# Performance work log

Hardware: AMD Instinct MI355X
Metric: run time of the kernel (lower is better)

The kernel has to match this reference:

```python
"""Hybrid decoder trunk: 4 interleaved layers alternating two causal token mixers.

Layer i uses mixer (i mod 2): even layers = widened short gated convolution mixer (LFM2 style),
odd layers = widened dilated sliding-window attention (LongNet mixture of dilations) with QK-norm
and a T5 relative-position bias table shared by all attention layers. Each layer is a single
pre-RMSNorm residual sub-layer whose branch carries a Mamba-style SiLU gate path.

Inputs:  x (BATCH, SEQ, D_MODEL) float32 plus per-layer weights (see setup_inputs).
Output:  (BATCH, SEQ, D_MODEL) residual stream after DEPTH layers.
"""
import math
import jax, jax.numpy as jnp
from jax import lax

D_MODEL = 1024
BATCH = 4
SEQ = 4096
DEPTH = 4

N_MIXERS = 2
CONV_EXPAND = 2
CONV_WIDTH = D_MODEL * CONV_EXPAND
CONV_K = 3
HEAD_DIM = 64
HEADS_PER_GROUP = D_MODEL // HEAD_DIM
DILATED_GROUPS = ((128, 1), (512, 4), (2048, 16))
N_GROUPS = len(DILATED_GROUPS)
ATTN_WIDTH = HEADS_PER_GROUP * HEAD_DIM
QKV_COLS = N_GROUPS * 3 * ATTN_WIDTH
BLOCK = 128
N_BUCKETS = 32
MAX_DISTANCE = 2048
EPS = 1e-6
N_CONV_LAYERS = (DEPTH + 1) // 2
N_ATTN_LAYERS = DEPTH // 2


def rms_norm(x, g):
    xf = x.astype(jnp.float32)
    y = xf * lax.rsqrt(jnp.mean(xf * xf, axis=-1, keepdims=True) + EPS)
    return (y * g.astype(jnp.float32)).astype(x.dtype)


def t5_bucket(dist):
    """Causal T5 bucket of a non-negative token distance (int32)."""
    max_exact = N_BUCKETS // 2
    d = jnp.maximum(dist, 1).astype(jnp.float32)
    large = max_exact + (jnp.log(d / max_exact) / math.log(MAX_DISTANCE / max_exact)
                         * (N_BUCKETS - max_exact)).astype(jnp.int32)
    large = jnp.minimum(large, N_BUCKETS - 1)
    return jnp.where(dist < max_exact, dist, large)


def short_conv_mixer(h, w_in, w_conv, w_out):
    """y = W_out( silu(z) * B * conv3(C * u) ), causal depthwise width-3 conv.
    h: (B,S,D); w_in: (D, 4*E); w_conv: (K, E); w_out: (E, D)."""
    S = h.shape[1]
    proj = h @ w_in
    b_gate, c_gate, u, z = jnp.split(proj, 4, axis=-1)
    v = c_gate * u
    vp = jnp.pad(v, ((0, 0), (CONV_K - 1, 0), (0, 0)))
    conv = sum(w_conv[k] * vp[:, k:k + S] for k in range(CONV_K))
    y = b_gate * conv * jax.nn.silu(z)
    return y @ w_out


def dilated_group_attention(q, k, v, bias_tab, window, dilation):
    """Causal dilated sliding-window attention for one head group.
    Query t attends to keys t - dilation*j, j = 0..window/dilation, gathered by stride:
    the sequence is split into `dilation` residue classes, each a dense sub-sequence on which
    the pattern is a causal local window, evaluated with banded 128-query blocks.
    q,k,v: (B,S,H,Dh); bias_tab: (N_BUCKETS, H).
    Returns out (B,S,H,Dh) and log softmax denominator lse (B,S,H) in float32."""
    B, S, H, Dh = q.shape
    L = S // dilation
    nb = -(-L // BLOCK)
    Lp = nb * BLOCK
    span = window // dilation

    def to_sub(t):
        t = t.reshape(B, L, dilation, H, Dh).transpose(0, 2, 3, 1, 4)
        t = jnp.pad(t, ((0, 0), (0, 0), (0, 0), (0, Lp - L), (0, 0)))
        return t.reshape(B, dilation, H, nb, BLOCK, Dh)

    def band(t):
        prev = jnp.pad(t, ((0, 0), (0, 0), (0, 0), (1, 0), (0, 0), (0, 0)))[:, :, :, :-1]
        return jnp.concatenate([prev, t], axis=4)

    qs = to_sub(q)
    kb = band(to_sub(k))
    vb = band(to_sub(v))
    logits = jnp.einsum('brhnqd,brhnkd->brhnqk', qs, kb).astype(jnp.float32) * (HEAD_DIM ** -0.5)

    a = jnp.arange(BLOCK)[:, None]
    kk = jnp.arange(2 * BLOCK)[None, :]
    step = BLOCK + a - kk
    blk = jnp.arange(nb)[:, None, None]
    key_pos = (blk - 1) * BLOCK + kk[None]
    valid = (step >= 0) & (step <= span) & (key_pos >= 0)
    bucket = t5_bucket(jnp.clip(step, 0, span) * dilation)
    bias = bias_tab.astype(jnp.float32)[bucket].transpose(2, 0, 1)[:, None]

    logits = jnp.where(valid, logits + bias, -jnp.inf)
    lse = jax.nn.logsumexp(logits, axis=-1)
    probs = jnp.exp(logits - lse[..., None])
    out = jnp.einsum('brhnqk,brhnkd->brhnqd', probs.astype(v.dtype), vb)

    out = out.reshape(B, dilation, H, Lp, Dh)[:, :, :, :L]
    out = out.transpose(0, 3, 1, 2, 4).reshape(B, S, H, Dh)
    lse = lse.reshape(B, dilation, H, Lp)[:, :, :, :L]
    lse = lse.transpose(0, 3, 1, 2).reshape(B, S, H)
    return out, lse


def dilated_attention_mixer(h, w_in, q_gain, k_gain, w_out, rel_bias):
    """Single combined projection -> 3 dilation groups (q,k,v each) + SiLU gate path.
    Group outputs of the same head slot are merged weighted by their softmax denominators.
    h: (B,S,D); w_in: (D, QKV_COLS + ATTN_WIDTH); q_gain/k_gain: (G, Dh);
    w_out: (ATTN_WIDTH, D); rel_bias: (N_BUCKETS, G*H)."""
    B, S, _ = h.shape
    proj = h @ w_in
    qkv = proj[..., :QKV_COLS].reshape(B, S, N_GROUPS, 3, HEADS_PER_GROUP, HEAD_DIM)
    z = proj[..., QKV_COLS:]
    outs, lses = [], []
    for g, (window, dilation) in enumerate(DILATED_GROUPS):
        q = rms_norm(qkv[:, :, g, 0], q_gain[g])
        k = rms_norm(qkv[:, :, g, 1], k_gain[g])
        bias_g = rel_bias[:, g * HEADS_PER_GROUP:(g + 1) * HEADS_PER_GROUP]
        o, l = dilated_group_attention(q, k, qkv[:, :, g, 2], bias_g, window, dilation)
        outs.append(o)
        lses.append(l)
    alpha = jax.nn.softmax(jnp.stack(lses, axis=0), axis=0)
    o = jnp.sum(alpha[..., None] * jnp.stack(outs, axis=0).astype(jnp.float32), axis=0)
    y = o.reshape(B, S, ATTN_WIDTH).astype(h.dtype) * jax.nn.silu(z)
    return y @ w_out


def setup_inputs(seed: int = 0) -> dict:
    key = jax.random.key(seed)
    ks = jax.random.split(key, 12)
    f32 = jnp.float32
    nc, na = N_CONV_LAYERS, N_ATTN_LAYERS
    x = jax.random.normal(ks[0], (BATCH, SEQ, D_MODEL), f32)
    conv_norm = 1.0 + 0.1 * jax.random.normal(ks[1], (nc, D_MODEL), f32)
    conv_w_in = jax.random.normal(ks[2], (nc, D_MODEL, 4 * CONV_WIDTH), f32) * D_MODEL ** -0.5
    conv_w = jax.random.normal(ks[3], (nc, CONV_K, CONV_WIDTH), f32) * CONV_K ** -0.5
    conv_w_out = jax.random.normal(ks[4], (nc, CONV_WIDTH, D_MODEL), f32) * CONV_WIDTH ** -0.5
    attn_norm = 1.0 + 0.1 * jax.random.normal(ks[5], (na, D_MODEL), f32)
    attn_w_in = jax.random.normal(ks[6], (na, D_MODEL, QKV_COLS + ATTN_WIDTH), f32) * D_MODEL ** -0.5
    attn_q_gain = 1.0 + 0.1 * jax.random.normal(ks[7], (na, N_GROUPS, HEAD_DIM), f32)
    attn_k_gain = 1.0 + 0.1 * jax.random.normal(ks[8], (na, N_GROUPS, HEAD_DIM), f32)
    attn_w_out = jax.random.normal(ks[9], (na, ATTN_WIDTH, D_MODEL), f32) * ATTN_WIDTH ** -0.5
    rel_bias = 0.5 * jax.random.normal(ks[10], (N_BUCKETS, N_GROUPS * HEADS_PER_GROUP), f32)
    return {"x": x, "conv_norm": conv_norm, "conv_w_in": conv_w_in, "conv_w": conv_w,
            "conv_w_out": conv_w_out, "attn_norm": attn_norm, "attn_w_in": attn_w_in,
            "attn_q_gain": attn_q_gain, "attn_k_gain": attn_k_gain, "attn_w_out": attn_w_out,
            "rel_bias": rel_bias}


def reference(x, conv_norm, conv_w_in, conv_w, conv_w_out, attn_norm, attn_w_in,
              attn_q_gain, attn_k_gain, attn_w_out, rel_bias):
    for i in range(DEPTH):
        j = i // N_MIXERS
        if i % N_MIXERS == 0:
            h = rms_norm(x, conv_norm[j])
            x = x + short_conv_mixer(h, conv_w_in[j], conv_w[j], conv_w_out[j])
        else:
            h = rms_norm(x, attn_norm[j])
            x = x + dilated_attention_mixer(h, attn_w_in[j], attn_q_gain[j], attn_k_gain[j],
                                            attn_w_out[j], rel_bias)
    return x
```

## Files before the change

kernel.hip:

```cpp
#include <hip/hip_runtime.h>
#include <cstdio>
#include <cstdint>
#include <cmath>
#define MK_PER_PHASE 0
#define OPT_C1 1
#define OPT_RES 1
#define OPT_A1 1
#define OPT_A3 1
#define OPT_A2 1
namespace pg8 {
#define PG8_LAS __attribute__((address_space(3)))
typedef unsigned short bf16_t;
typedef short bf16x8 __attribute__((ext_vector_type(8)));
typedef float f32x4 __attribute__((ext_vector_type(4)));
typedef unsigned u32x4 __attribute__((ext_vector_type(4)));
constexpr int BM = 256, BK = 64, HALF = 128, HTB = HALF * BK * 2  , STAGE_BYTES = 8 * HTB, NXCD = 8, WGM = 8;

__host__ __device__ __forceinline__ int lds_byte(int r, int c) { const int st = (r >> 4) * 2 + (c >> 5), rr = r & 15, cc = c & 31, ob = rr * 64 + cc * 2; return st * 1024 + (ob ^ (((ob >> 9) & 1) << 5)); }
__host__ __device__ __forceinline__ void stage_rc(int b, int& R, int& C) { const int st = b / 1024, sb = b % 1024, swz = sb ^ (((sb >> 9) & 1) << 5); R = (st >> 1) * 16 + swz / 64; C = (st & 1) * 32 + (swz % 64) / 2; }
__host__ __device__ __forceinline__ int perm32(int rho) { const int n = rho >> 4, i = rho & 15; return 8 * (i >> 2) + 4 * n + (i & 3); }

struct Unit { int pm, pn; };
struct Gemm { const bf16_t* A; const bf16_t* Bt; int M, N, K; };

struct StaticOrder {
    int nM, nN, nwg, G, c;
    __host__ __device__ void init(int M, int N, int G_, int c_) { nM = M / BM; nN = N / BM; nwg = nM * nN; G = G_; c = c_; }
    __host__ __device__ bool next(int i, Unit& u) const {
        const long L = (long)i * G + c; if (L >= nwg) return false;
        int wgid = (int)L; { const int q = nwg / NXCD, r = nwg % NXCD, xcd = wgid % NXCD, off = wgid / NXCD; wgid = (xcd < r ? xcd * (q + 1) : r * (q + 1) + (xcd - r) * q) + off; }
        const int nig = WGM * nN, gid = wgid / nig, fm = gid * WGM, gsz = (nM - fm) < WGM ? (nM - fm) : WGM;
        u.pm = fm + ((wgid % nig) % gsz); u.pn = (wgid % nig) / gsz; return true;
    }
    __device__ __forceinline__ void a_ready(const Unit&) const {}
    __device__ __forceinline__ void done(const Unit&) const {}
};

__device__ __forceinline__ unsigned cvt_pk_bf16(float lo, float hi) { unsigned r; asm volatile("v_cvt_pk_bf16_f32 %0, %1, %2" : "=v"(r) : "v"(lo), "v"(hi)); return r; }
typedef float f32x2 __attribute__((ext_vector_type(2)));

template <class Epi, class Sched, bool ALIGN_EPI = false, bool SP2 = false>
__device__ __forceinline__ void gemm_phase(PG8_LAS unsigned char* lds, const Gemm g, const Sched& S, const Epi& E) {
    const int tid = threadIdx.x, wid = __builtin_amdgcn_readfirstlane(tid >> 6), lane = tid & 63, wr = wid >> 2, wc = wid & 3, fr = lane & 15, fq = lane >> 4;
    const int K = g.K, nt = K / BK;
    unsigned voffA[2], voffB[2];
#pragma unroll
    for (int i = 0; i < 2; ++i) { int R, C; stage_rc(tid * 16 + i * 8192, R, C); const int Rb = Epi::PERM ? ((R & ~31) + perm32(R & 31)) : R;
        voffA[i] = (unsigned)(R * K + C) * 2u; voffB[i] = (unsigned)(Rb * K + C) * 2u; }
    const size_t kstep = (size_t)(BK * 2);
    const size_t hstep = (size_t)HALF * K * 2;
    const size_t tstep = 2 * hstep;
    const unsigned ldsw = (unsigned)wid * 1024u;
    const int aoff = lds_byte(wr * 64 + fr, fq * 8), boff = lds_byte(wc * 32 + fr, fq * 8);
#define PG8_SA(b, h) (((b) * 2 + (h)) * HTB)
#define PG8_SB(b, h) ((4 + (b) * 2 + (h)) * HTB)
#define PG8_STAGE(bufoff, gbase, voff) do { _Pragma("unroll") for (int _i = 0; _i < 2; ++_i) \
        __builtin_amdgcn_global_load_lds((const unsigned*)((const char*)(gbase) + (voff)[_i]), (PG8_LAS unsigned*)(lds + (bufoff) + ldsw + _i * 8192), 16, 0, 0); } while (0)
#define PG8_LDA(dst, b, h) do { _Pragma("unroll") for (int m = 0; m < 4; ++m) _Pragma("unroll") for (int k = 0; k < 2; ++k) dst[m][k] = *(const PG8_LAS bf16x8*)(lds + PG8_SA(b, h) + aoff + m * 2048 + k * 1024); } while (0)
#define PG8_LDB(dst, b, h) do { _Pragma("unroll") for (int n = 0; n < 2; ++n) _Pragma("unroll") for (int k = 0; k < 2; ++k) dst[n][k] = *(const PG8_LAS bf16x8*)(lds + PG8_SB(b, h) + boff + n * 2048 + k * 1024); } while (0)
#define PG8_MMA(ai, bj, At, Bt) do { __builtin_amdgcn_s_setprio(1); _Pragma("unroll") for (int m = 0; m < 4; ++m) _Pragma("unroll") for (int n = 0; n < 2; ++n) _Pragma("unroll") for (int k = 0; k < 2; ++k) \
        acc[ai][bj][m][n] = __builtin_amdgcn_mfma_f32_16x16x32_bf16(Bt[n][k], At[m][k], acc[ai][bj][m][n], 0, 0, 0); __builtin_amdgcn_s_setprio(0); } while (0)
#define PG8_WAIT_V(n) asm volatile("s_waitcnt vmcnt(" #n ")" ::: "memory")
// ... 62 lines not shown
            PG8_BAR; PG8_WAIT_L(0); PG8_MMA(1, 0, At, B0); PG8_BAR; PG8_SCHED;
            PG8_STAGE(PG8_SB(1, 1), b3 + hstep, voffB);
            PG8_WAIT_V(6); PG8_BAR; PG8_MMA(1, 1, At, B1); PG8_BAR;
            }
        }
        if constexpr (ALIGN_EPI) { if (wr == 0) PG8_BAR; }
        if constexpr (!Epi::AFTER_DRAIN) { E(acc, cur, wr, wc, fr, fq); if constexpr (Epi::DUP) { asm volatile("" ::: "memory"); E(acc, cur, wr, wc, fr, fq); } S.done(cur); }
        if (!has_next) break;
#pragma unroll
        for (int a = 0; a < 2; ++a)
#pragma unroll
            for (int b = 0; b < 2; ++b)
#pragma unroll
                for (int m = 0; m < 4; ++m)
#pragma unroll
                    for (int n = 0; n < 2; ++n) acc[a][b][m][n] = (f32x4){0.f, 0.f, 0.f, 0.f};
        cur = nxt; cA = nA; cB = nB; ++ui;
        if constexpr (ALIGN_EPI) { if (wr == 1) PG8_BAR; }
    }
    PG8_WAIT_V(0);
    if constexpr (!ALIGN_EPI) { if (wr == 0) PG8_BAR; }
    PG8_BAR;
    if constexpr (Epi::AFTER_DRAIN) { E.fused(acc, cur, wr, wc, fr, fq, lds, wid, lane); S.done(cur); }
#undef PG8_SA
#undef PG8_SB
#undef PG8_STAGE
#undef PG8_LDA
#undef PG8_LDB
#undef PG8_MMA
#undef PG8_WAIT_V
#undef PG8_WAIT_L
#undef PG8_BAR
#undef PG8_SCHED
}
}

constexpr int BATCH = 4, SEQ = 4096, DM = 1024, MROWS = BATCH * SEQ;
constexpr int CE = 2048, CN = 4 * CE;
constexpr int NH = 16, HD = 64, NG = 3, QKVC = 9216, AN = 10240;
constexpr float EPS = 1e-6f, LOG2E = 1.4426950408889634f, QSCALE = 0.125f * LOG2E;
constexpr int NPHASE = 23;

constexpr size_t MiB = 1u << 20;
constexpr size_t WS_CTL = 0, CTL_ZERO_BYTES = 1 * MiB;
constexpr size_t WS_SSQ = 1 * MiB;
constexpr size_t WS_W1 = 2 * MiB, WS_W2 = 34 * MiB, WS_W3 = 42 * MiB, WS_W4 = 82 * MiB;
constexpr size_t WS_LSE = 86 * MiB;
constexpr size_t WS_BIAS = 89 * MiB;
constexpr size_t WS_XB = 90 * MiB;
constexpr size_t WS_CV = 122 * MiB, WS_CG = 186 * MiB;
constexpr size_t WS_QO = 122 * MiB;
constexpr size_t WS_K = 218 * MiB, WS_V = 250 * MiB, WS_Y = WS_K;
constexpr size_t WS_END = 282 * MiB;
constexpr int CW_TMO = 0, CW_BAR = 4096;

#define GAS __attribute__((address_space(1)))
#define LAS __attribute__((address_space(3)))
typedef unsigned short bf16;
typedef unsigned v4u __attribute__((ext_vector_type(4)));
typedef unsigned v2u __attribute__((ext_vector_type(2)));
typedef float f32x4 __attribute__((ext_vector_type(4)));
typedef short bf16x8 __attribute__((ext_vector_type(8)));
typedef GAS unsigned gu32;
#define RLX_AGENT __ATOMIC_RELAXED, __HIP_MEMORY_SCOPE_AGENT
#define LDS_WAIT() asm volatile("s_waitcnt lgkmcnt(0)" ::: "memory")
#define VM_WAIT() asm volatile("s_waitcnt vmcnt(0)" ::: "memory")
__device__ __forceinline__ unsigned f2bf(float f) { unsigned u = __builtin_bit_cast(unsigned, f); return (u + 0x7fffu + ((u >> 16) & 1u)) >> 16; }
typedef float f32x2_t __attribute__((ext_vector_type(2))); typedef __bf16 bf16x2_t __attribute__((ext_vector_type(2)));
__device__ __forceinline__ unsigned pk2(float lo, float hi) { f32x2_t v = {lo, hi}; bf16x2_t b = __builtin_convertvector(v, bf16x2_t); return __builtin_bit_cast(unsigned, b); }
__device__ __forceinline__ float bf2f(unsigned h) { return __builtin_bit_cast(float, h << 16); }
__device__ __forceinline__ float bflo(unsigned w) { return __builtin_bit_cast(float, w << 16); }
__device__ __forceinline__ float bfhi(unsigned w) { return __builtin_bit_cast(float, w & 0xffff0000u); }
__device__ __forceinline__ float sigmoidf_(float z) { return __builtin_amdgcn_rcpf(1.0f + __builtin_amdgcn_exp2f(-z * LOG2E)); }
__device__ __forceinline__ float row_rs(const float* ssq, int row) {
    const f32x4* p = (const f32x4*)(ssq + (size_t)row * 16);
    const f32x4 s = (p[0] + p[1]) + (p[2] + p[3]);
    return 1.0f / sqrtf(((s.x + s.y) + (s.z + s.w)) * (1.0f / DM) + EPS);
}
__device__ __forceinline__ float wave_sum(float v) {
#pragma unroll
    for (int o = 1; o < 64; o <<= 1) v += __shfl_xor(v, o);
    return v;
}
__device__ __forceinline__ int t5_bucket(int d) {
    if (d < 16) return d;
    int b = 15;
    b += (d >= 16); b += (d >= 22); b += (d >= 30); b += (d >= 40); b += (d >= 54); b += (d >= 73); b += (d >= 99); b += (d >= 134);
    b += (d >= 182); b += (d >= 246); b += (d >= 332); b += (d >= 450); b += (d >= 609); b += (d >= 825); b += (d >= 1117); b += (d >= 1513);
    return b;
}

#define XB_TMO      128
#define XB_XCNT(j)  (256  + 64 * (j))
#define XB_XSUB(j)  (1280 + 64 * (j))
#define XB_XGEN(j)  (2304 + 64 * (j))
#define XB_TOP      3328
#define XB_TOPGEN   3392
#define XCD_BAR_WORDS 3456
#define XB_SPIN_CAP (1u << 18)

__device__ __forceinline__ unsigned xb_ld(unsigned* p)              { return __hip_atomic_load(p, __ATOMIC_RELAXED, __HIP_MEMORY_SCOPE_AGENT); }
__device__ __forceinline__ unsigned xb_add(unsigned* p, unsigned v) { return __hip_atomic_fetch_add(p, v, __ATOMIC_RELAXED, __HIP_MEMORY_SCOPE_AGENT); }
__device__ __forceinline__ unsigned xb_xcc_id() { return (unsigned)__builtin_amdgcn_s_getreg((3 << 11) | 20) & 0xFu; }
#define XB_SPIN(cond, bar) do { unsigned _sp = 0; while (cond) { __builtin_amdgcn_s_sleep(1); \
    if ((++_sp & 255u) == 0u) { if (xb_ld(&(bar)[XB_TMO])) break; if (_sp > XB_SPIN_CAP) { atomicAdd(&(bar)[XB_TMO], 1u); break; } } } } while (0)

// ... 40 lines not shown
            else XB_SPIN(xb_ld(&bar[XB_TOPGEN]) == tg, bar);
            __builtin_amdgcn_fence(__ATOMIC_ACQUIRE, "agent");
            xb_add(&bar[XB_XGEN(b.x)], 1u);
            asm volatile("s_waitcnt vmcnt(0)" ::: "memory");
        } else {
            XB_SPIN(xb_ld(&bar[XB_XGEN(b.x)]) == gen, bar);
            __builtin_amdgcn_fence(__ATOMIC_ACQUIRE, "agent");
            asm volatile("s_waitcnt vmcnt(0)" ::: "memory");
        }
    }
    __syncthreads();
}

#ifndef DUP_EPI
#define DUP_EPI 0
#endif
namespace epi {
using pg8::Unit; using pg8::bf16_t;

__device__ __forceinline__ void rows_rs(const float* ssq, int row0  , int fq, float (&rs)[2][4]) {
    f32x4 pp[2][4];
#pragma unroll
    for (int ai = 0; ai < 2; ++ai)
#pragma unroll
        for (int m = 0; m < 4; ++m) pp[ai][m] = *(const f32x4*)(ssq + (size_t)(row0 + ai * 128 + m * 16) * 16 + 4 * fq);
#pragma unroll
    for (int ai = 0; ai < 2; ++ai)
#pragma unroll
        for (int m = 0; m < 4; ++m) { float t = (pp[ai][m][0] + pp[ai][m][1]) + (pp[ai][m][2] + pp[ai][m][3]); t += __shfl_xor(t, 16); t += __shfl_xor(t, 32); rs[ai][m] = __builtin_amdgcn_rsqf(t * (1.0f / DM) + EPS); }
}
struct ConvIn {
    static constexpr bool PERM = false, AFTER_DRAIN = false, DUP = (DUP_EPI != 0);
    const float* ssq; bf16_t* V; bf16_t* G;
    __device__ __forceinline__ void operator()(const f32x4 (&acc)[2][2][4][2], const Unit& u, int wr, int wc, int fr, int fq) const {
        const int ch0 = u.pn * 64 + wc * 16 + 4 * fq;
        float rsv[2][4]; rows_rs(ssq, u.pm * 256 + wr * 64 + fr, fq, rsv);
#pragma unroll
        for (int ai = 0; ai < 2; ++ai)
#pragma unroll
            for (int m = 0; m < 4; ++m) {
                const int row = u.pm * 256 + ai * 128 + wr * 64 + m * 16 + fr;
                const float rs = rsv[ai][m];
                const f32x4 b = acc[ai][0][m][0] * rs, c = acc[ai][0][m][1] * rs, uu = acc[ai][1][m][0] * rs, z = acc[ai][1][m][1] * rs;
                const f32x4 v = c * uu;
                f32x4 g;
#pragma unroll
                for (int i = 0; i < 4; ++i) g[i] = b[i] * z[i] * sigmoidf_(z[i]);
                v2u wv, wg; wv.x = pk2(v[0], v[1]); wv.y = pk2(v[2], v[3]); wg.x = pk2(g[0], g[1]); wg.y = pk2(g[2], g[3]);
                *(v2u*)(V + (size_t)row * CE + ch0) = wv;
                *(v2u*)(G + (size_t)row * CE + ch0) = wg;
            }
    }
};
struct Resid {
    static constexpr bool PERM = false, AFTER_DRAIN = false, DUP = false;
    const float* xin; float* xout; bf16_t* xb; float* ssq;
    __device__ __forceinline__ void operator()(const f32x4 (&acc)[2][2][4][2], const Unit& u, int wr, int wc, int fr, int fq) const {
        const int col0 = u.pn * 256 + wc * 32 + 4 * fq;
        const size_t off0 = (size_t)(u.pm * 256 + wr * 64 + fr) * DM + col0;
        f32x4 pre[4][2][2];
#pragma unroll
        for (int i = 0; i < 4; ++i)
#pragma unroll
            for (int bj = 0; bj < 2; ++bj)
#pragma unroll
                for (int n = 0; n < 2; ++n) pre[i][bj][n] = *(const f32x4*)(xin + off0 + (size_t)(16 * i) * DM + bj * 128 + n * 16);
#pragma unroll
        for (int i = 0; i < 8; ++i) {
            const int ai = i >> 2, m = i & 3;
            const size_t off = off0 + (size_t)(ai * 128 + m * 16) * DM;
            float ss = 0.f; f32x4 xn[2][2];
#pragma unroll
            for (int bj = 0; bj < 2; ++bj)
#pragma unroll
                for (int n = 0; n < 2; ++n) { xn[bj][n] = pre[i & 3][bj][n] + acc[ai][bj][m][n]; const f32x4 t = xn[bj][n]; ss += (t[0] * t[0] + t[1] * t[1]) + (t[2] * t[2] + t[3] * t[3]); }
            if (i < 4) {
#pragma unroll
                for (int bj = 0; bj < 2; ++bj)
#pragma unroll
                    for (int n = 0; n < 2; ++n) pre[i & 3][bj][n] = *(const f32x4*)(xin + off + (size_t)128 * DM + bj * 128 + n * 16);
            }
#pragma unroll
            for (int bj = 0; bj < 2; ++bj)
#pragma unroll
                for (int n = 0; n < 2; ++n) {
                    *(f32x4*)(xout + off + bj * 128 + n * 16) = xn[bj][n];
                    v2u w; w.x = pk2(xn[bj][n][0], xn[bj][n][1]); w.y = pk2(xn[bj][n][2], xn[bj][n][3]);
                    *(v2u*)(xb + off + bj * 128 + n * 16) = w;
                }
            ss += __shfl_xor(ss, 16); ss += __shfl_xor(ss, 32);
            if (fq == 0) ssq[(size_t)(u.pm * 256 + ai * 128 + wr * 64 + m * 16 + fr) * 16 + u.pn * 4 + wc] = ss;
        }
    }
};
struct QKV {
    static constexpr bool PERM = true, AFTER_DRAIN = false, DUP = (DUP_EPI != 0);
    const float* ssq; bf16_t* Q; bf16_t* K; bf16_t* Vv; const float* qg; const float* kg;
    __device__ __forceinline__ void operator()(const f32x4 (&acc)[2][2][4][2], const Unit& u, int wr, int wc, int fr, int fq) const {
        const int which = u.pn >> 2, h = (u.pn & 3) * 4 + wc;
        bf16_t* base = Q + (ptrdiff_t)(which == 1) * (K - Q) + (ptrdiff_t)(which == 2) * (Vv - Q);
        const float* gp = qg + (ptrdiff_t)(which == 1) * (kg - qg); const float gsc = which == 0 ? QSCALE : 1.0f; const bool nrm = which < 2;
        const f32x4 g00 = *(const f32x4*)(gp + 8 * fq), g01 = *(const f32x4*)(gp + 8 * fq + 4), g10 = *(const f32x4*)(gp + 32 + 8 * fq), g11 = *(const f32x4*)(gp + 32 + 8 * fq + 4);
        float rsv[2][4]; rows_rs(ssq, u.pm * 256 + wr * 64 + fr, fq, rsv);
#pragma unroll
        for (int ai = 0; ai < 2; ++ai)
#pragma unroll
// ... 217 lines not shown
    constexpr int I1 = (DM / 64) * (CN / 64), I2 = (CE / 64) * (DM / 64), I3 = (DM / 64) * (AN / 64), I4 = (DM / 64) * (DM / 64), IL = I1 + I2 + I3 + I4;
    for (int it = gw; it < 2 * IL; it += NGW) {
        const int j = it / IL; int r = it % IL;
        if (r < I1) { p0_transpose_item<1>(P.conv_w_in + (size_t)j * DM * CN, DM, CN, P.conv_norm + j * DM, W1 + (size_t)j * CN * DM, scr, r, lane); continue; } r -= I1;
        if (r < I2) { p0_transpose_item<0>(P.conv_w_out + (size_t)j * CE * DM, CE, DM, nullptr, W2 + (size_t)j * DM * CE, scr, r, lane); continue; } r -= I2;
        if (r < I3) { p0_transpose_item<3>(P.attn_w_in + (size_t)j * DM * AN, DM, AN, P.attn_norm + j * DM, W3 + (size_t)j * AN * DM, scr, r, lane); continue; } r -= I3;
        p0_transpose_item<0>(P.attn_w_out + (size_t)j * DM * DM, DM, DM, nullptr, W4 + (size_t)j * DM * DM, scr, r, lane);
    }
    bf16* XB = (bf16*)(P.ws + WS_XB); float* SSQ = (float*)(P.ws + WS_SSQ);
    for (int m = 2 * gw; m < MROWS; m += 2 * NGW) {
        const GAS f32x4* xr = (const GAS f32x4*)(P.x + (size_t)m * DM) + lane;
        GAS v2u* o8 = (GAS v2u*)(XB + (size_t)m * DM) + lane;
        f32x4 v[8];
#pragma unroll
        for (int jj = 0; jj < 8; ++jj) v[jj] = xr[64 * jj];
        float s0 = 0.f, s1 = 0.f;
#pragma unroll
        for (int jj = 0; jj < 8; ++jj) { const f32x4 t = v[jj]; const float q = (t.x * t.x + t.y * t.y) + (t.z * t.z + t.w * t.w); if (jj < 4) s0 += q; else s1 += q;
            v2u w; w.x = pk2(t.x, t.y); w.y = pk2(t.z, t.w); o8[64 * jj] = w; }
        s0 = wave_sum(s0); s1 = wave_sum(s1);
        if (lane < 32) SSQ[(size_t)m * 16 + lane] = lane == 0 ? s0 : (lane == 16 ? s1 : 0.f);
    }
    float* BT = (float*)(P.ws + WS_BIAS);
    for (int i = vcu * 512 + tid; i < NG * NH * 132; i += G * 512) {
        const int g = i / (NH * 132), r = i % (NH * 132), h = r / 132, st = r % 132;
        const int dil = g == 0 ? 1 : (g == 1 ? 4 : 16);
        BT[i] = st <= 128 ? P.rel_bias[t5_bucket(st * dil) * (NG * NH) + g * NH + h] * LOG2E : 0.f;
    }
}
template <bool WRAP> __device__ __forceinline__ void conv_pass(const bf16* V, const bf16* GY, bf16* OUT, const float* cw  , int gtid, int gthreads) {
    for (int idx = gtid; idx < MROWS * (CE / 8); idx += gthreads) {
        const int row = idx / (CE / 8), e0 = (idx % (CE / 8)) * 8, t = row & (SEQ - 1);
        const size_t o = (size_t)row * CE + e0;
        const v4u g = *(const v4u*)(GY + o), v2 = *(const v4u*)(V + o);
        v4u v1 = (v4u){0u, 0u, 0u, 0u}, v0 = (v4u){0u, 0u, 0u, 0u};
        if (t >= 1) v1 = *(const v4u*)(V + o - CE);
        if (t >= 2) v0 = *(const v4u*)(V + o - 2 * CE);
        float w0[8], w1[8], w2[8];
#pragma unroll
        for (int c = 0; c < 2; ++c) { const f32x4 a = *(const f32x4*)(cw + e0 + 4 * c), b = *(const f32x4*)(cw + CE + e0 + 4 * c), d = *(const f32x4*)(cw + 2 * CE + e0 + 4 * c);
#pragma unroll
            for (int i = 0; i < 4; ++i) { w0[4 * c + i] = a[i]; w1[4 * c + i] = b[i]; w2[4 * c + i] = d[i]; } }
        float y[8];
#pragma unroll
        for (int i = 0; i < 4; ++i) {
            y[2 * i] = bflo(g[i]) * (w0[2 * i] * bflo(v0[i]) + w1[2 * i] * bflo(v1[i]) + w2[2 * i] * bflo(v2[i]));
            y[2 * i + 1] = bfhi(g[i]) * (w0[2 * i + 1] * bfhi(v0[i]) + w1[2 * i + 1] * bfhi(v1[i]) + w2[2 * i + 1] * bfhi(v2[i]));
        }
        v4u w; w.x = pk2(y[0], y[1]); w.y = pk2(y[2], y[3]); w.z = pk2(y[4], y[5]); w.w = pk2(y[6], y[7]);
        *(v4u*)(OUT + (WRAP ? (o & (size_t)(16 * 1024 * 1024 - 1)) : o)) = w;
    }
}

namespace attn {
typedef float f32x16 __attribute__((ext_vector_type(16)));
typedef short s16x4 __attribute__((ext_vector_type(4)));
typedef short v4i16_t __attribute__((ext_vector_type(4)));
constexpr int L_K = 0, L_V = 49152, L_B = 98304, L_O = 118784, L_END = 151552, L_WS = 151552 + 256;
static_assert(L_O + 8 * 4096 == L_END && L_B + 5 * 4096 == L_O, "attention LDS map");
__device__ __forceinline__ int crow(int r, int hi) { return (r & 3) + 8 * (r >> 2) + 4 * hi; }
__device__ __forceinline__ s16x4 vtr(LAS const unsigned char* p) { return __builtin_bit_cast(s16x4, __builtin_amdgcn_ds_read_tr16_b64_v4i16((LAS v4i16_t*)p)); }
__device__ __forceinline__ float swapmax(float m) { auto rr = __builtin_amdgcn_permlane32_swap(__float_as_uint(m), __float_as_uint(m), false, false); return fmaxf(__uint_as_float(rr[0]), __uint_as_float(rr[1])); }
__device__ __forceinline__ float swapsum(float m) { auto rr = __builtin_amdgcn_permlane32_swap(__float_as_uint(m), __float_as_uint(m), false, false); return __uint_as_float(rr[0]) + __uint_as_float(rr[1]); }

#define ATT_BAR() asm volatile("s_waitcnt lgkmcnt(0)\n\ts_barrier" ::: "memory")
__device__ __forceinline__ void glds16(const void* gsrc, unsigned lds_dst) { unsigned keep;
    asm volatile("s_mov_b32 %0, m0\n\ts_mov_b32 m0, %2\n\ts_nop 0\n\tglobal_load_lds_dwordx4 %1, off\n\ts_mov_b32 m0, %0" : "=&s"(keep) : "v"(gsrc), "s"(lds_dst) : "memory"); }
template <int DIL> struct Job {
    int bh, c, n0, h; size_t rowb;
    __device__ __forceinline__ void decode(int id) { constexpr int CPC = (SEQ / DIL) / 256; bh = id >> 4; const int sub = id & 15; c = sub / CPC; n0 = (sub % CPC) * 256; h = bh & 15; rowb = (size_t)(bh >> 4) * SEQ; }
};
template <int DIL, bool ISV> __device__ __forceinline__ void issue_kv(LAS unsigned char* lds, const bf16* src, const Job<DIL>& J, int w, int lane) {
#pragma unroll
    for (int i = 0; i < 6; ++i) {
        const int kb = w * 6 + i, row = kb * 8 + (lane >> 3), pc = lane & 7;
        int pos = J.n0 - 128 + row; pos = pos < 0 ? 0 : pos;
        const size_t ro = (J.rowb + (size_t)pos * DIL + J.c) * DM + J.h * HD;
        const int sw = ISV ? ((((pc >> 2) ^ ((row >> 1) & 1)) * 32) + (pc & 3) * 8) : ((pc ^ ((row >> 1) & 7)) * 8);
        glds16(src + ro + sw, (unsigned)__builtin_amdgcn_readfirstlane((int)((unsigned)(uintptr_t)lds + (ISV ? L_V : L_K) + kb * 1024)));
    }
}
__device__ __forceinline__ void ld16_asm(bf16x8& dst, const bf16* p) { asm volatile("global_load_dwordx4 %0, %1, off" : "=v"(dst) : "v"(p) : "memory"); }

template <int DIL> __device__ __forceinline__ void phase(LAS unsigned char* lds, const bf16* QO, bf16* OUT, const bf16* Kg, const bf16* Vg, const float* biasT  , float* lse  , int vcu, int G) {
    const int tid = threadIdx.x, lane = tid & 63, r32 = lane & 31, hi = lane >> 5;
    const int w = __builtin_amdgcn_readfirstlane(tid >> 6);
    constexpr int NJS = BATCH * NH * 16;
    int id = vcu * 4;
    if (id >= NJS) return;
    Job<DIL> J; J.decode(id);
    bf16x8 q0, q1, q2, q3;
    issue_kv<DIL, false>(lds, Kg, J, w, lane);
    { const bf16* qp = QO + (J.rowb + (size_t)(J.n0 + 32 * w + r32) * DIL + J.c) * DM + J.h * HD + hi * 8; ld16_asm(q0, qp); ld16_asm(q1, qp + 16); ld16_asm(q2, qp + 32); ld16_asm(q3, qp + 48); }
    issue_kv<DIL, true>(lds, Vg, J, w, lane);
    int cur_bh = -1; bool first = true;
    for (;;) {
        const int nid = id + (((id & 3) == 3) ? (G * 4 - 3) : 1);
        const bool has_next = nid < NJS;
        Job<DIL> JN; JN.decode(has_next ? nid : id);
        if (J.bh != cur_bh) {
            cur_bh = J.bh;
#pragma unroll
            for (int i = 0; i < 10; ++i) {
                const int e = tid + 512 * i, j = e >> 10, rem = e & 1023, rg = rem >> 8, ln = (rem & 255) >> 2, i4 = rem & 3;
                const int r = 4 * rg + i4, a = ln & 31, hh = ln >> 5, kk = 32 * j + crow(r, hh), step = 128 + a - kk;
                float val = -INFINITY;
                if (step >= 0 && step <= 128) val = biasT[J.h * 132 + step];
                ((LAS float*)(lds + L_B))[e] = val;
            }
        }
        if (first) { first = false; asm volatile("s_waitcnt vmcnt(6)" : "+v"(q0), "+v"(q1), "+v"(q2), "+v"(q3) :: "memory"); }
// ... 73 lines not shown
            for (int d0 = 0; d0 < 2; ++d0) stg[orow * 64 + d0 * 32 + r32] = (bf16)(pk2(o[d0][r] * rli[r], 0.f) & 0xffffu); }
        asm volatile("s_waitcnt lgkmcnt(0)" ::: "memory");
#pragma unroll
        for (int i = 0; i < 4; ++i) { const int row = i * 8 + (lane >> 3), ch = lane & 7; const v4u v = *(const LAS v4u*)(stg + row * 64 + ch * 8);
            *(v4u*)(OUT + (rowb + (size_t)(n0 + 32 * w + row) * DIL + c) * DM + h * HD + ch * 8) = v; }
        if (!has_next) break;
        asm volatile("s_waitcnt vmcnt(6)" : "+v"(n0q), "+v"(n1q), "+v"(n2q), "+v"(n3q) :: "memory");
        id = nid; J = JN; q0 = n0q; q1 = n1q; q2 = n2q; q3 = n3q;
    }
    asm volatile("s_waitcnt vmcnt(0) lgkmcnt(0)\n\ts_barrier" ::: "memory");
}
#undef ATT_BAR
}

#ifndef OPT_C1
#define OPT_C1 0
#endif
#ifndef OPT_RES
#define OPT_RES 0
#endif
#ifndef OPT_A1
#define OPT_A1 0
#endif
#ifndef OPT_A2
#define OPT_A2 0
#endif
#ifndef OPT_A3
#define OPT_A3 0
#endif
#ifndef DUP_A2
#define DUP_A2 0
#endif
#ifndef DUP_A1
#define DUP_A1 0
#endif
#ifndef DUP_C1
#define DUP_C1 0
#endif
#ifndef DUP_A3
#define DUP_A3 0
#endif
#ifndef DUP_P0
#define DUP_P0 0
#endif
#ifndef DUP_C3
#define DUP_C3 0
#endif
#ifndef DUP_C2
#define DUP_C2 0
#endif
#ifndef DUP_BAR
#define DUP_BAR 0
#endif
#ifndef MK_PER_PHASE
#define MK_PER_PHASE 1
#endif
constexpr int LDS_BYTES = 155648;
constexpr int MISC_OFF = 151552;
struct Args { const float* in[11]; float* out; unsigned char* ws; int ph_lo, ph_hi; };

template <int PH> __device__ __forceinline__ void run_phase(const Args& args, LAS unsigned char* lds) {
    const int tid = threadIdx.x, lane = tid & 63, wave = __builtin_amdgcn_readfirstlane(tid >> 6);
    const int G = gridDim.x, bx = blockIdx.x, vcu = (G % 8 == 0) ? (bx % 8) * (G / 8) + bx / 8 : bx;
    unsigned char* ws = args.ws;
    float* SSQ = (float*)(ws + WS_SSQ); bf16* XB = (bf16*)(ws + WS_XB);
    LAS float* smf = (LAS float*)lds;
    const int gtid = vcu * 512 + tid, gthreads = G * 512;
    (void)lane; (void)wave; (void)smf; (void)gtid; (void)gthreads; (void)SSQ; (void)XB;
    if constexpr (PH == 0) {
        Ptrs P;
        P.x = args.in[0]; P.conv_norm = args.in[1]; P.conv_w_in = args.in[2]; P.conv_w = args.in[3]; P.conv_w_out = args.in[4]; P.attn_norm = args.in[5];
        P.attn_w_in = args.in[6]; P.q_gain = args.in[7]; P.k_gain = args.in[8]; P.attn_w_out = args.in[9]; P.rel_bias = args.in[10]; P.out = args.out; P.ws = args.ws;
#if DUP_P0
        p0_prologue(P, lds, vcu, G, wave, lane, tid);
#endif
        p0_prologue(P, lds, vcu, G, wave, lane, tid);
    } else {
        constexpr int p = PH - 1, j = p / 11, s = p % 11;
        if constexpr (s == 0) {
            bf16* CV = (bf16*)(ws + WS_CV); bf16* CG = (bf16*)(ws + WS_CG);
#if OPT_C1
            pg8::Gemm g{XB, (const bf16*)(ws + WS_W1) + (size_t)j * CN * DM, MROWS, CN, DM}; pg8::StaticOrder S; S.init(MROWS, CN, G, bx);
            epi::ConvIn E{SSQ, CV, CG};
#if DUP_C1
            pg8::gemm_phase<epi::ConvIn, pg8::StaticOrder, true, true>(lds, g, S, E);
#endif
            pg8::gemm_phase<epi::ConvIn, pg8::StaticOrder, true, true>(lds, g, S, E);
#else
            naive::c1(smf, XB, SSQ, args.in[2] + (size_t)j * DM * CN, args.in[1] + j * DM, CV, CG, bx, G);
#endif
        } else if constexpr (s == 1) {
#if DUP_C2
            conv_pass<true>((const bf16*)(ws + WS_CV), (bf16*)(ws + WS_CG), (bf16*)(ws + WS_END), args.in[3] + (size_t)j * 3 * CE, gtid, gthreads);
#endif
            conv_pass<false>((const bf16*)(ws + WS_CV), (bf16*)(ws + WS_CG), (bf16*)(ws + WS_CG), args.in[3] + (size_t)j * 3 * CE, gtid, gthreads);
        } else if constexpr (s == 2 || s == 10) {
            const bf16* A = (const bf16*)(ws + (s == 2 ? WS_CG : WS_Y)); constexpr int K = s == 2 ? CE : DM;
            const float* xin = (j == 0 && s == 2) ? args.in[0] : args.out;
#if OPT_RES
            pg8::Gemm g{A, (const bf16*)(ws + (s == 2 ? WS_W2 : WS_W4)) + (size_t)j * DM * K, MROWS, DM, K}; pg8::StaticOrder S; S.init(MROWS, DM, G, bx);
            epi::Resid E{xin, args.out, XB, SSQ};
#if DUP_C3
            if constexpr (j == 0 && s == 2) pg8::gemm_phase<epi::Resid, pg8::StaticOrder, false, true>(lds, g, S, E);
#endif
            pg8::gemm_phase<epi::Resid, pg8::StaticOrder, false, true>(lds, g, S, E);
#else
            naive::resid(smf, A, K, s == 2 ? args.in[4] + (size_t)j * CE * DM : args.in[9] + (size_t)j * DM * DM, xin, args.out, XB, SSQ, bx, G);
#endif
        } else if constexpr (s == 9) {
            const bf16* O0 = (const bf16*)(ws + WS_QO); const bf16* O1 = O0 + (size_t)MROWS * DM; const bf16* O2 = O1 + (size_t)MROWS * DM;
            float* LSE = (float*)(ws + WS_LSE); bf16* YB = (bf16*)(ws + WS_Y);
#if OPT_A3
            pg8::Gemm g{XB, (const bf16*)(ws + WS_W3) + (size_t)j * AN * DM + (size_t)QKVC * DM, MROWS, DM, DM}; pg8::StaticOrder S; S.init(MROWS, DM, G, bx);
            epi::ZMerge E{SSQ, O0, O1, O2, LSE, YB};
#if DUP_A3
            pg8::gemm_phase<epi::ZMerge, pg8::StaticOrder, false, true>(lds, g, S, E);
#endif
            pg8::gemm_phase<epi::ZMerge, pg8::StaticOrder, false, true>(lds, g, S, E);
#else
            naive::a3(smf, XB, SSQ, args.in[6] + (size_t)j * DM * AN, args.in[5] + j * DM, O0, O1, O2, LSE, YB, bx, G);
#endif
        } else {
            constexpr int g = (s - 3) >> 1; bf16* QO = (bf16*)(ws + WS_QO) + (size_t)g * MROWS * DM;
            bf16* KB = (bf16*)(ws + WS_K); bf16* VB = (bf16*)(ws + WS_V);
            if constexpr (((s - 3) & 1) == 0) {
#if OPT_A1
                pg8::Gemm gm{XB, (const bf16*)(ws + WS_W3) + (size_t)j * AN * DM + (size_t)g * 3072 * DM, MROWS, 3072, DM}; pg8::StaticOrder S; S.init(MROWS, 3072, G, bx);
                epi::QKV E{SSQ, QO, KB, VB, args.in[7] + (j * NG + g) * HD, args.in[8] + (j * NG + g) * HD};
#if DUP_A1
                pg8::gemm_phase<epi::QKV, pg8::StaticOrder, true, true>(lds, gm, S, E);
#endif
                pg8::gemm_phase<epi::QKV, pg8::StaticOrder, true, true>(lds, gm, S, E);
#else
                naive::a1(smf, XB, SSQ, args.in[6] + (size_t)j * DM * AN, args.in[5] + j * DM, g, args.in[7] + (j * NG + g) * HD, args.in[8] + (j * NG + g) * HD, QO, KB, VB, bx, G);
#endif
            } else {
                constexpr int dil = g == 0 ? 1 : (g == 1 ? 4 : 16);
                float* LSE = (float*)(ws + WS_LSE); const float* BT = (const float*)(ws + WS_BIAS);
#if OPT_A2
#if DUP_A2
                attn::phase<dil>(lds, QO, (bf16*)(ws + WS_END), KB, VB, BT + g * NH * 132, LSE + (size_t)g * MROWS * 16, vcu, G);
#endif
                attn::phase<dil>(lds, QO, QO, KB, VB, BT + g * NH * 132, LSE + (size_t)g * MROWS * 16, vcu, G);
#else
                naive::a2(QO, KB, VB, BT + g * NH * 132, LSE + (size_t)g * MROWS * 16, dil, gtid, gthreads);
#endif
            }
        }
    }
}

__global__ void __launch_bounds__(512, 2) mk_fwd(Args args) {
    extern __shared__ __attribute__((aligned(16))) unsigned char lds_raw[];
    LAS unsigned char* lds = (LAS unsigned char*)lds_raw;
    volatile LAS unsigned* MISC = (volatile LAS unsigned*)(lds + MISC_OFF);
    for (int u = threadIdx.x; u < (LDS_BYTES - MISC_OFF) / 4; u += 512) ((LAS unsigned*)(lds + MISC_OFF))[u] = 0u;
    __syncthreads();
    gu32* ctl = (gu32*)(args.ws + WS_CTL);
    XcdBarrier bar; bar.bar = (unsigned*)(ctl + CW_BAR); bar.x = 0; bar.st = nullptr;
    const int lo = args.ph_lo, hi = args.ph_hi;
    if (hi - lo > 1) bar = xcd_barrier_post((unsigned*)(ctl + CW_BAR), MISC + 8);
#if DUP_BAR
#define RUN(k) if (lo <= (k) && (k) < hi) { run_phase<(k)>(args, lds); if ((k) + 1 < hi) { xcd_barrier(bar); xcd_barrier(bar); } }
#else
#define RUN(k) if (lo <= (k) && (k) < hi) { run_phase<(k)>(args, lds); if ((k) + 1 < hi) xcd_barrier(bar); }
#endif
    RUN(0) RUN(1) RUN(2) RUN(3) RUN(4) RUN(5) RUN(6) RUN(7) RUN(8) RUN(9) RUN(10) RUN(11)
    RUN(12) RUN(13) RUN(14) RUN(15) RUN(16) RUN(17) RUN(18) RUN(19) RUN(20) RUN(21) RUN(22)
#undef RUN
}

extern "C" void kernel_launch(void* const* d_in, const int* in_sizes, int n_in, void* d_out, int out_size, void* d_ws, size_t ws_size, hipStream_t stream) {
    static int grid = 0;
    if (grid == 0) {
        if (n_in != 11 || in_sizes[0] != MROWS * DM || out_size != MROWS * DM || ws_size < WS_END) { fprintf(stderr, "kernel_launch: unexpected shapes (n_in %d, ws %zu); nothing launched\n", n_in, ws_size); grid = -1; return; }
        int dev = 0, cus = 0, per_cu = 0;
        if (hipGetDevice(&dev) != hipSuccess || hipDeviceGetAttribute(&cus, hipDeviceAttributeMultiprocessorCount, dev) != hipSuccess) { grid = -1; return; }
        if (hipFuncSetAttribute((const void*)mk_fwd, hipFuncAttributeMaxDynamicSharedMemorySize, LDS_BYTES) != hipSuccess) { fprintf(stderr, "kernel_launch: hipFuncSetAttribute failed\n"); grid = -1; return; }
        if (hipOccupancyMaxActiveBlocksPerMultiprocessor(&per_cu, (const void*)mk_fwd, 512, LDS_BYTES) != hipSuccess || per_cu < 1) { fprintf(stderr, "kernel_launch: occupancy query says %d blocks per CU; nothing launched\n", per_cu); (void)hipGetLastError(); grid = -1; return; }
        grid = cus;
    }
    if (grid < 0) return;
    (void)hipMemsetAsync((char*)d_ws + WS_CTL, 0, CTL_ZERO_BYTES, stream);
    Args a{};
    for (int i = 0; i < 11; ++i) a.in[i] = (const float*)d_in[i];
    a.out = (float*)d_out; a.ws = (unsigned char*)d_ws;
#if MK_PER_PHASE
    for (int ph = 0; ph < NPHASE; ++ph) { a.ph_lo = ph; a.ph_hi = ph + 1; hipLaunchKernelGGL(mk_fwd, dim3(grid), dim3(512), LDS_BYTES, stream, a); }
#else
    a.ph_lo = 0; a.ph_hi = NPHASE; hipLaunchKernelGGL(mk_fwd, dim3(grid), dim3(512), LDS_BYTES, stream, a);
#endif
}
```

Before: 1.814 ms.

## Fuse causal depthwise conv into conv input GEMM epilogue with halo fixup

Computes the width-3 causal conv and gating inside the conv input-projection GEMM epilogue, exchanging halo rows between warps through LDS. Tile-boundary rows that depend on the previous tile are written to a side buffer and patched at the start of the next GEMM phase. This removes the separate conv pass, its grid barrier and the round trip of the V intermediate through global memory. In exchange it adds an in-epilogue barrier, larger LDS use and a workspace region beyond the previous end, which could break if the workspace is not large enough.

```diff
diff --git a/kernel.hip b/kernel.hip
--- a/kernel.hip
+++ b/kernel.hip
@@ -8,6 +8,7 @@
 #define OPT_A1 1
 #define OPT_A3 1
 #define OPT_A2 1
+#define FUSE_CONV 1
 namespace pg8 {
 #define PG8_LAS __attribute__((address_space(3)))
 typedef unsigned short bf16_t;
@@ -176,6 +177,7 @@
 constexpr size_t WS_QO = 122 * MiB;
 constexpr size_t WS_K = 218 * MiB, WS_V = 250 * MiB, WS_Y = WS_K;
 constexpr size_t WS_END = 282 * MiB;
+constexpr size_t WS_SIDE = 316 * MiB;
 constexpr int CW_TMO = 0, CW_BAR = 4096;
 
 #define GAS __attribute__((address_space(1)))
@@ -322,6 +324,74 @@
             }
     }
 };
+
+struct ConvFused {
+    static constexpr bool PERM = false, AFTER_DRAIN = false, DUP = false;
+    const float* ssq; bf16_t* Y; const float* cw; float* side; LAS unsigned char* xch;
+    static __device__ __forceinline__ f32x4 unpk(v2u p) { return (f32x4){bflo(p.x), bfhi(p.x), bflo(p.y), bfhi(p.y)}; }
+    __device__ __forceinline__ void operator()(const f32x4 (&acc)[2][2][4][2], const Unit& u, int wr, int wc, int fr, int fq) const {
+        const int ch0 = u.pn * 64 + wc * 16 + 4 * fq;
+        float rsv[2][4]; rows_rs(ssq, u.pm * 256 + wr * 64 + fr, fq, rsv);
+        const f32x4 w0 = *(const f32x4*)(cw + ch0), w1 = *(const f32x4*)(cw + CE + ch0), w2 = *(const f32x4*)(cw + 2 * CE + ch0);
+        v2u vq[2][4]; f32x4 gt[2][4];
+#pragma unroll
+        for (int ai = 0; ai < 2; ++ai)
+#pragma unroll
+            for (int m = 0; m < 4; ++m) {
+                const float rs = rsv[ai][m];
+                const f32x4 b = acc[ai][0][m][0] * rs, c = acc[ai][0][m][1] * rs, uu = acc[ai][1][m][0] * rs, z = acc[ai][1][m][1] * rs;
+                const f32x4 v = c * uu;
+                vq[ai][m].x = pk2(v[0], v[1]); vq[ai][m].y = pk2(v[2], v[3]);
+#pragma unroll
+                for (int i = 0; i < 4; ++i) gt[ai][m][i] = b[i] * z[i] * sigmoidf_(z[i]);
+            }
+        LAS unsigned char* my = xch + (wr * 4 + wc) * 2720 + fq * 8;
+        LAS unsigned char* other = xch + ((1 - wr) * 4 + wc) * 2720 + fq * 8;
+        const bool seq_start = (u.pm & 15) == 0;
+        if (fr >= 14) {
+            const int hr = fr - 14;
+            *(LAS v2u*)(other + ((wr == 0 ? 0 : 66) + hr) * 40) = vq[0][3];
+            if (wr == 0) *(LAS v2u*)(other + (66 + hr) * 40) = vq[1][3];
+            else *(f32x4*)(side + ((size_t)u.pm * 6 + 4 + hr) * CE + ch0) = unpk(vq[1][3]);
+        }
+        if (wr == 0 && fr < 2) *(LAS v2u*)(my + fr * 40) = (v2u){0u, 0u};
+#pragma unroll
+        for (int m = 0; m < 4; ++m) *(LAS v2u*)(my + (2 + 16 * m + fr) * 40) = vq[0][m];
+        asm volatile("s_waitcnt lgkmcnt(0)\n\ts_barrier" ::: "memory");
+#pragma unroll
+        for (int ai = 0; ai < 2; ++ai) {
+            if (ai == 1) {
+#pragma unroll
+                for (int m = 0; m < 4; ++m) *(LAS v2u*)(my + (2 + 16 * m + fr) * 40) = vq[1][m];
+                asm volatile("s_waitcnt lgkmcnt(0)" ::: "memory");
+            }
+#pragma unroll
+            for (int m = 0; m < 4; ++m) {
+                const int k = 16 * m + fr;
+                int r1 = k + 1, r2 = k;
+                if (ai == 1) { if (k < 1) r1 = 67; if (k < 2) r2 = 66 + k; }
+                const f32x4 p1 = unpk(*(const LAS v2u*)(my + r1 * 40)), p2 = unpk(*(const LAS v2u*)(my + r2 * 40)), v = unpk(vq[ai][m]);
+#ifdef DBG_NOPREV
+                const f32x4 cv = w2 * v + (w1 * p1 + w0 * p2) * 0.0f;
+#else
+                const f32x4 cv = w2 * v + w1 * p1 + w0 * p2;
+#endif
+#ifdef DBG_Y0
+                const f32x4 y = gt[ai][m] * cv * 0.0f;
+#else
+                const f32x4 y = gt[ai][m] * cv;
+#endif
+                const int row = u.pm * 256 + ai * 128 + wr * 64 + k;
+                v2u wy; wy.x = pk2(y[0], y[1]); wy.y = pk2(y[2], y[3]);
+                *(v2u*)(Y + (size_t)row * CE + ch0) = wy;
+                if (ai == 0 && m == 0 && wr == 0 && fr < 2 && !seq_start) {
+                    *(f32x4*)(side + ((size_t)u.pm * 6 + fr) * CE + ch0) = gt[0][0];
+                    *(f32x4*)(side + ((size_t)u.pm * 6 + 2 + fr) * CE + ch0) = cv;
+                }
+            }
+        }
+    }
+};
 struct Resid {
     static constexpr bool PERM = false, AFTER_DRAIN = false, DUP = false;
     const float* xin; float* xout; bf16_t* xb; float* ssq;
@@ -645,11 +715,23 @@
     }
 }
 
+__device__ __forceinline__ void conv_fixup(bf16* Y, const float* side, const float* cw, int pm, int tid) {
+    if ((pm & 15) == 0) return;
+    const int ch = 4 * tid;
+    const f32x4 g0 = *(const f32x4*)(side + ((size_t)pm * 6 + 0) * CE + ch), g1 = *(const f32x4*)(side + ((size_t)pm * 6 + 1) * CE + ch);
+    const f32x4 c0 = *(const f32x4*)(side + ((size_t)pm * 6 + 2) * CE + ch), c1 = *(const f32x4*)(side + ((size_t)pm * 6 + 3) * CE + ch);
+    const f32x4 va = *(const f32x4*)(side + ((size_t)(pm - 1) * 6 + 4) * CE + ch), vb = *(const f32x4*)(side + ((size_t)(pm - 1) * 6 + 5) * CE + ch);
+    const f32x4 w0 = *(const f32x4*)(cw + ch), w1 = *(const f32x4*)(cw + CE + ch);
+    const f32x4 y0 = g0 * (c0 + w1 * vb + w0 * va), y1 = g1 * (c1 + w0 * vb);
+    v2u a, b; a.x = pk2(y0[0], y0[1]); a.y = pk2(y0[2], y0[3]); b.x = pk2(y1[0], y1[1]); b.y = pk2(y1[2], y1[3]);
+    *(v2u*)(Y + (size_t)(pm * 256) * CE + ch) = a; *(v2u*)(Y + (size_t)(pm * 256 + 1) * CE + ch) = b;
+}
+
 namespace attn {
 typedef float f32x16 __attribute__((ext_vector_type(16)));
 typedef short s16x4 __attribute__((ext_vector_type(4)));
 typedef short v4i16_t __attribute__((ext_vector_type(4)));
-constexpr int L_K = 0, L_V = 49152, L_B = 98304, L_O = 118784, L_END = 151552, L_WS = 151552 + 256;
+constexpr int L_K = 0, L_V = 49152, L_B = 98304, L_O = 118784, L_END = 151552, L_WS = 155648 + 256;
 static_assert(L_O + 8 * 4096 == L_END && L_B + 5 * 4096 == L_O, "attention LDS map");
 __device__ __forceinline__ int crow(int r, int hi) { return (r & 3) + 8 * (r >> 2) + 4 * hi; }
 __device__ __forceinline__ s16x4 vtr(LAS const unsigned char* p) { return __builtin_bit_cast(s16x4, __builtin_amdgcn_ds_read_tr16_b64_v4i16((LAS v4i16_t*)p)); }
@@ -829,11 +911,15 @@
 #ifndef DUP_BAR
 #define DUP_BAR 0
 #endif
+#ifndef FUSE_CONV
+#define FUSE_CONV 0
+#endif
 #ifndef MK_PER_PHASE
 #define MK_PER_PHASE 1
 #endif
-constexpr int LDS_BYTES = 155648;
-constexpr int MISC_OFF = 151552;
+constexpr int LDS_BYTES = 159744;
+constexpr int XCH_OFF = 131072;
+constexpr int MISC_OFF = 155648;
 struct Args { const float* in[11]; float* out; unsigned char* ws; int ph_lo, ph_hi; };
 
 template <int PH> __device__ __forceinline__ void run_phase(const Args& args, LAS unsigned char* lds) {
@@ -858,24 +944,35 @@
             bf16* CV = (bf16*)(ws + WS_CV); bf16* CG = (bf16*)(ws + WS_CG);
 #if OPT_C1
             pg8::Gemm g{XB, (const bf16*)(ws + WS_W1) + (size_t)j * CN * DM, MROWS, CN, DM}; pg8::StaticOrder S; S.init(MROWS, CN, G, bx);
+#if FUSE_CONV
+            epi::ConvFused E{SSQ, CG, args.in[3] + (size_t)j * 3 * CE, (float*)(ws + WS_SIDE), lds + XCH_OFF};
+            pg8::gemm_phase<epi::ConvFused, pg8::StaticOrder, true, true>(lds, g, S, E);
+#else
             epi::ConvIn E{SSQ, CV, CG};
 #if DUP_C1
             pg8::gemm_phase<epi::ConvIn, pg8::StaticOrder, true, true>(lds, g, S, E);
 #endif
             pg8::gemm_phase<epi::ConvIn, pg8::StaticOrder, true, true>(lds, g, S, E);
+#endif
 #else
             naive::c1(smf, XB, SSQ, args.in[2] + (size_t)j * DM * CN, args.in[1] + j * DM, CV, CG, bx, G);
 #endif
         } else if constexpr (s == 1) {
+#if !(FUSE_CONV && OPT_C1)
 #if DUP_C2
             conv_pass<true>((const bf16*)(ws + WS_CV), (bf16*)(ws + WS_CG), (bf16*)(ws + WS_END), args.in[3] + (size_t)j * 3 * CE, gtid, gthreads);
 #endif
             conv_pass<false>((const bf16*)(ws + WS_CV), (bf16*)(ws + WS_CG), (bf16*)(ws + WS_CG), args.in[3] + (size_t)j * 3 * CE, gtid, gthreads);
+#endif
         } else if constexpr (s == 2 || s == 10) {
             const bf16* A = (const bf16*)(ws + (s == 2 ? WS_CG : WS_Y)); constexpr int K = s == 2 ? CE : DM;
             const float* xin = (j == 0 && s == 2) ? args.in[0] : args.out;
 #if OPT_RES
             pg8::Gemm g{A, (const bf16*)(ws + (s == 2 ? WS_W2 : WS_W4)) + (size_t)j * DM * K, MROWS, DM, K}; pg8::StaticOrder S; S.init(MROWS, DM, G, bx);
+#if FUSE_CONV && OPT_C1 && !defined(NOFIX)
+            if constexpr (s == 2) { pg8::Unit fu; for (int i = 0; S.next(i, fu); ++i) conv_fixup((bf16*)(ws + WS_CG), (const float*)(ws + WS_SIDE), args.in[3] + (size_t)j * 3 * CE, fu.pm, tid);
+                asm volatile("s_waitcnt vmcnt(0)" ::: "memory"); __syncthreads(); }
+#endif
             epi::Resid E{xin, args.out, XB, SSQ};
 #if DUP_C3
             if constexpr (j == 0 && s == 2) pg8::gemm_phase<epi::Resid, pg8::StaticOrder, false, true>(lds, g, S, E);
@@ -937,10 +1034,15 @@
     XcdBarrier bar; bar.bar = (unsigned*)(ctl + CW_BAR); bar.x = 0; bar.st = nullptr;
     const int lo = args.ph_lo, hi = args.ph_hi;
     if (hi - lo > 1) bar = xcd_barrier_post((unsigned*)(ctl + CW_BAR), MISC + 8);
+#ifdef KEEP_NOP_BAR
+#define PH_NOP(k) 0
+#else
+#define PH_NOP(k) (FUSE_CONV && OPT_C1 && (k) > 0 && (((k) - 1) % 11) == 1)
+#endif
 #if DUP_BAR
-#define RUN(k) if (lo <= (k) && (k) < hi) { run_phase<(k)>(args, lds); if ((k) + 1 < hi) { xcd_barrier(bar); xcd_barrier(bar); } }
+#define RUN(k) if (lo <= (k) && (k) < hi && !PH_NOP(k)) { run_phase<(k)>(args, lds); if ((k) + 1 < hi) { xcd_barrier(bar); xcd_barrier(bar); } }
 #else
-#define RUN(k) if (lo <= (k) && (k) < hi) { run_phase<(k)>(args, lds); if ((k) + 1 < hi) xcd_barrier(bar); }
+#define RUN(k) if (lo <= (k) && (k) < hi && !PH_NOP(k)) { run_phase<(k)>(args, lds); if ((k) + 1 < hi) xcd_barrier(bar); }
 #endif
     RUN(0) RUN(1) RUN(2) RUN(3) RUN(4) RUN(5) RUN(6) RUN(7) RUN(8) RUN(9) RUN(10) RUN(11)
     RUN(12) RUN(13) RUN(14) RUN(15) RUN(16) RUN(17) RUN(18) RUN(19) RUN(20) RUN(21) RUN(22)
```

Measured after the change: 1.716 ms. 5.4% less time.
